# Kernel tuning notes

Measured on AMD Instinct MI355X. Metric: run time of the kernel, lower is better.

The kernel has to match this reference:

```python
import jax, jax.numpy as jnp
from jax import lax
import numpy as np

D_MODEL = 1024
BATCH = 8
SEQ = 4096
DEPTH = 4

GRID_W = 64
CTX_LEN = 256
N_MOD = 6
NORM_EPS = 1e-6
ATT_HEADS = 8
ATT_KV_HEADS = 2
HEAD_DIM = 64
WINDOW = 128
ATT_BLOCK = 128
ROPE_BASE = 10000.0
ROPE_PAIRS = HEAD_DIM // 4
ATT_Q = ATT_HEADS * HEAD_DIM
ATT_KV = ATT_KV_HEADS * HEAD_DIM
MLSTM_HEADS = 4
MLSTM_HEAD_DIM = 64
MLSTM_CHUNK = 64
M_W = MLSTM_HEADS * MLSTM_HEAD_DIM
M_GATES = 4 * MLSTM_HEADS
LRU_WIDTH = 256
LRU_BLOCKS = 4
LRU_BW = LRU_WIDTH // LRU_BLOCKS
LRU_C = 8.0
CONV_WIDTH = 4
CONV_LEFT = CONV_WIDTH // 2
D_IN = ATT_Q + 2 * ATT_KV + 4 * M_W + M_GATES + 2 * LRU_WIDTH
D_MIX = ATT_Q + M_W + LRU_WIDTH
D_FF = -(-8 * D_MODEL // (3 * 256)) * 256


def rms_norm(x, g):
    xf = x.astype(jnp.float32)
    y = xf * lax.rsqrt(jnp.mean(xf * xf, axis=-1, keepdims=True) + NORM_EPS)
    return (y * g.astype(jnp.float32)).astype(x.dtype)


def modulate(h, shift, scale):
    return h * (1 + scale) + shift


def flip_streams(a, n_ctx):
    return jnp.concatenate([a[:, :n_ctx][:, ::-1], a[:, n_ctx:][:, ::-1]], axis=1)


def rotate(x, cos, sin):
    x1, x2 = jnp.split(x, 2, axis=-1)
    cos, sin = cos.astype(x.dtype), sin.astype(x.dtype)
    return jnp.concatenate([x1 * cos - x2 * sin, x2 * cos + x1 * sin], axis=-1)


def rope_axial(x, rope):
    cos_r, sin_r, cos_c, sin_c = rope
    half = HEAD_DIM // 2
    return jnp.concatenate([rotate(x[..., :half], cos_r, sin_r), rotate(x[..., half:], cos_c, sin_c)], axis=-1)


def windowed_gqa(q_l, k_l, v_l, q_c, k_c, v_c, sink, rope, need_ctx):
    B, S, _ = q_l.shape
    n_ctx = k_c.shape[1]
    G = ATT_HEADS // ATT_KV_HEADS
    scale = HEAD_DIM ** -0.5
    f32 = jnp.float32
    q = rope_axial(q_l.reshape(B, S, ATT_HEADS, HEAD_DIM), rope) * scale
    k = rope_axial(k_l.reshape(B, S, ATT_KV_HEADS, HEAD_DIM), rope)
    v = v_l.reshape(B, S, ATT_KV_HEADS, HEAD_DIM)
    kc = k_c.reshape(B, n_ctx, ATT_KV_HEADS, HEAD_DIM)
    vc = v_c.reshape(B, n_ctx, ATT_KV_HEADS, HEAD_DIM)
    nb = S // ATT_BLOCK
    qb = q.reshape(B, nb, ATT_BLOCK, ATT_KV_HEADS, G, HEAD_DIM)

    def band(a):
        ap = jnp.pad(a, ((0, 0), (ATT_BLOCK, ATT_BLOCK), (0, 0), (0, 0)))
        ap = ap.reshape(B, nb + 2, ATT_BLOCK, ATT_KV_HEADS, HEAD_DIM)
        return jnp.concatenate([ap[:, :-2], ap[:, 1:-1], ap[:, 2:]], axis=2)

    kw, vw = band(k), band(v)
    blk = jnp.arange(nb)[:, None, None] * ATT_BLOCK
    qpos = blk + jnp.arange(ATT_BLOCK)[None, :, None]
    kpos = blk - ATT_BLOCK + jnp.arange(3 * ATT_BLOCK)[None, None, :]
    valid = (jnp.abs(qpos - kpos) <= WINDOW) & (kpos >= 0) & (kpos < S)
    s_loc = jnp.einsum('bnqkgd,bnskd->bnkgqs', qb, kw).astype(f32)
    s_loc = jnp.where(valid[None, :, None, None], s_loc, -jnp.inf)
    s_ctx = jnp.einsum('bnqkgd,bckd->bnkgqc', qb, kc).astype(f32)
    sink_h = sink.astype(f32).reshape(ATT_KV_HEADS, G, 1, 1)
    s_sink = jnp.broadcast_to(sink_h, s_loc.shape[:-1] + (1,))
    p = jax.nn.softmax(jnp.concatenate([s_loc, s_ctx, s_sink], axis=-1), axis=-1).astype(v.dtype)
    L = 3 * ATT_BLOCK
    o = (jnp.einsum('bnkgqs,bnskd->bnqkgd', p[..., :L], vw)
         + jnp.einsum('bnkgqc,bckd->bnqkgd', p[..., L:L + n_ctx], vc))
    out_l = o.reshape(B, S, ATT_Q)
    out_c = None
    if need_ctx:
        qc = q_c.reshape(B, n_ctx, ATT_KV_HEADS, G, HEAD_DIM) * scale
        s = jnp.einsum('bqkgd,bckd->bkgqc', qc, kc).astype(f32)
        s = jnp.concatenate([s, jnp.broadcast_to(sink_h, s.shape[:-1] + (1,))], axis=-1)
        pc = jax.nn.softmax(s, axis=-1).astype(vc.dtype)
        out_c = jnp.einsum('bkgqc,bckd->bqkgd', pc[..., :n_ctx], vc).reshape(B, n_ctx, ATT_Q)
    return out_l, out_c


def mlstm_chunkwise(q, k, v, log_i, log_f):
    B, T, H, dh = q.shape
    L = MLSTM_CHUNK
    N = T // L
    to_chunks = lambda a: jnp.moveaxis(a.reshape(B, N, L, H, -1), 3, 1)
    qc, kc, vc = to_chunks(q), to_chunks(k), to_chunks(v)
    li = jnp.moveaxis(log_i.reshape(B, N, L, H), 3, 1)
    lf = jnp.moveaxis(log_f.reshape(B, N, L, H), 3, 1)
    b = jnp.cumsum(lf, axis=-1)
    g = b[..., -1]
    a = g[..., None] - b + li
    m_loc = jnp.max(a, axis=-1)
    w = jnp.exp(a - m_loc[..., None])
    C_loc = jnp.einsum('bhnl,bhnld,bhnle->bhnde', w, kc, vc)
    n_loc = jnp.einsum('bhnl,bhnld->bhnd', w, kc)

    def step(carry, xs):
        C, n, m = carry
        g_j, m_j, C_j, n_j = xs
        m_new = jnp.maximum(g_j + m, m_j)
        f_prev = jnp.exp(g_j + m - m_new)
        f_loc = jnp.exp(m_j - m_new)
        C_new = f_prev[..., None, None] * C + f_loc[..., None, None] * C_j
        n_new = f_prev[..., None] * n + f_loc[..., None] * n_j
        return (C_new, n_new, m_new), (C, n, m)

    init = (jnp.zeros((B, H, dh, dh), q.dtype), jnp.zeros((B, H, dh), q.dtype), jnp.zeros((B, H), q.dtype))
    xs = (jnp.moveaxis(g, 2, 0), jnp.moveaxis(m_loc, 2, 0), jnp.moveaxis(C_loc, 2, 0), jnp.moveaxis(n_loc, 2, 0))
    _, (C0, n0, m0) = lax.scan(step, init, xs)
    C0, n0, m0 = jnp.moveaxis(C0, 0, 2), jnp.moveaxis(n0, 0, 2), jnp.moveaxis(m0, 0, 2)
    tril = jnp.tril(jnp.ones((L, L), dtype=bool))
    d_log = jnp.where(tril, b[..., :, None] - b[..., None, :] + li[..., None, :], -jnp.inf)
    m_inter = b + m0[..., None]
    m_t = jnp.maximum(jnp.max(d_log, axis=-1), m_inter)
    f_inter = jnp.exp(m_inter - m_t)
    s = jnp.einsum('bhntd,bhnsd->bhnts', qc, kc) * jnp.exp(d_log - m_t[..., None])
    num = (f_inter[..., None] * jnp.einsum('bhntd,bhnde->bhnte', qc, C0)
           + jnp.einsum('bhnts,bhnse->bhnte', s, vc))
    den = f_inter * jnp.einsum('bhntd,bhnd->bhnt', qc, n0) + jnp.sum(s, axis=-1)
    h = num / jnp.maximum(jnp.abs(den), jnp.exp(-m_t))[..., None]
    return jnp.moveaxis(h, 1, 3).reshape(B, T, H, dh)


def head_norm(h, g):
    mu = jnp.mean(h, axis=-1, keepdims=True)
    var = jnp.mean(jnp.square(h - mu), axis=-1, keepdims=True)
    y = (h - mu) * lax.rsqrt(var + NORM_EPS)
    return y.reshape(h.shape[0], h.shape[1], -1) * g.astype(jnp.float32)


def mlstm_mixer(q_l, k_l, v_l, o_l, g_l, q_c, k_c, v_c, o_c, g_c, gate_b, norm_g, need_ctx):
    n_ctx = q_c.shape[1]
    f32 = jnp.float32
    heads = lambda a: a.astype(f32).reshape(a.shape[0], a.shape[1], MLSTM_HEADS, MLSTM_HEAD_DIM)
    gates = lambda a: a.astype(f32).reshape(a.shape[0], a.shape[1], 4, MLSTM_HEADS) + gate_b.astype(f32)
    q = jnp.concatenate([heads(q_c), heads(q_l)], axis=1)
    k = jnp.concatenate([heads(k_c), heads(k_l)], axis=1) * (MLSTM_HEAD_DIM ** -0.5)
    v = jnp.concatenate([heads(v_c), heads(v_l)], axis=1)
    gt = jnp.concatenate([gates(g_c), gates(g_l)], axis=1)
    h_f = mlstm_chunkwise(q, k, v, gt[:, :, 0], jax.nn.log_sigmoid(gt[:, :, 1]))
    fl = lambda a: flip_streams(a, n_ctx)
    h_b = fl(mlstm_chunkwise(fl(q), fl(k), fl(v), fl(gt[:, :, 2]), fl(jax.nn.log_sigmoid(gt[:, :, 3]))))
    h = h_f + h_b
    finish = lambda hh, o: (jax.nn.sigmoid(o.astype(f32)) * head_norm(hh, norm_g)).astype(o.dtype)
    out_l = finish(h[:, n_ctx:], o_l)
    out_c = finish(h[:, :n_ctx], o_c) if need_ctx else None
    return out_l, out_c


def dwconv(x, w, b):
    T = x.shape[1]
    xp = jnp.pad(x, ((0, 0), (CONV_LEFT, CONV_WIDTH - 1 - CONV_LEFT), (0, 0)))
    return b + sum(w[j] * xp[:, j:j + T] for j in range(CONV_WIDTH))


def block_diag(x, w):
    B, T, _ = x.shape
    y = jnp.einsum('btni,nij->btnj', x.reshape(B, T, LRU_BLOCKS, LRU_BW), w)
    return y.reshape(B, T, LRU_WIDTH)


def linear_scan(a, u):
    def comb(lhs, rhs):
        al, ul = lhs
        ar, ur = rhs
        return al * ar, ar * ul + ur
    _, h = lax.associative_scan(comb, (a, u), axis=1)
    return h


def rglru_mixer(x_l, y_l, x_c, y_c, conv_w, conv_b, gate_w, gate_b, lam, need_ctx):
    n_ctx = x_c.shape[1]
    f32 = jnp.float32
    cw, cb = conv_w.astype(f32), conv_b.astype(f32)
    seq = jnp.concatenate([dwconv(x_c.astype(f32), cw, cb), dwconv(x_l.astype(f32), cw, cb)], axis=1)
    h = 0.0
    for d in range(2):
        r = jax.nn.sigmoid(block_diag(seq, gate_w[d, 0].astype(f32)) + gate_b[d, 0].astype(f32))
        i = jax.nn.sigmoid(block_diag(seq, gate_w[d, 1].astype(f32)) + gate_b[d, 1].astype(f32))
        log_a = -LRU_C * r * jax.nn.softplus(-lam[d].astype(f32))
        a = jnp.exp(log_a)
        u = jnp.sqrt(-jnp.expm1(2.0 * log_a)) * (i * seq)
        if d == 0:
            h = h + linear_scan(a, u)
        else:
            h = h + flip_streams(linear_scan(flip_streams(a, n_ctx), flip_streams(u, n_ctx)), n_ctx)
    out_l = (h[:, n_ctx:] * jax.nn.gelu(y_l.astype(f32))).astype(x_l.dtype)
    out_c = (h[:, :n_ctx] * jax.nn.gelu(y_c.astype(f32))).astype(x_c.dtype) if need_ctx else None
    return out_l, out_c


def token_mixers(p_l, p_c, rope, sink, m_gate_b, m_norm, conv_w, conv_b, lru_w, lru_b, lru_lam, need_ctx):
    sizes = [ATT_Q, ATT_KV, ATT_KV, M_W, M_W, M_W, M_W, M_GATES, LRU_WIDTH, LRU_WIDTH]
    pts = np.cumsum(sizes)[:-1].tolist()
    aq, ak, av, mq, mk, mv, mo, mg, rx, ry = jnp.split(p_l, pts, axis=-1)
    cq, ck, cv, cmq, cmk, cmv, cmo, cmg, crx, cry = jnp.split(p_c, pts, axis=-1)
    att_l, att_c = windowed_gqa(aq, ak, av, cq, ck, cv, sink, rope, need_ctx)
    mem_l, mem_c = mlstm_mixer(mq, mk, mv, mo, mg, cmq, cmk, cmv, cmo, cmg, m_gate_b, m_norm, need_ctx)
    rec_l, rec_c = rglru_mixer(rx, ry, crx, cry, conv_w, conv_b, lru_w, lru_b, lru_lam, need_ctx)
# ... rest of the reference not shown
```

## Files before the change

### kernel.hip

```cpp
#include <hip/hip_runtime.h>
#include <hip/hip_cooperative_groups.h>
#include <cstdio>
#include <cstdint>
namespace cg = cooperative_groups;
namespace pg8 {
#define PG8_LAS __attribute__((address_space(3)))
typedef unsigned short bf16_t;
typedef short bf16x8 __attribute__((ext_vector_type(8)));
typedef float f32x4 __attribute__((ext_vector_type(4)));
typedef unsigned u32x4 __attribute__((ext_vector_type(4)));
constexpr int BM = 256, BK = 64, HALF = 128, HTB = HALF * BK * 2  , STAGE_BYTES = 8 * HTB, NXCD = 8, WGM = 8;

__host__ __device__ __forceinline__ int lds_byte(int r, int c) { const int st = (r >> 4) * 2 + (c >> 5), rr = r & 15, cc = c & 31, ob = rr * 64 + cc * 2; return st * 1024 + (ob ^ (((ob >> 9) & 1) << 5)); }
__host__ __device__ __forceinline__ void stage_rc(int b, int& R, int& C) { const int st = b / 1024, sb = b % 1024, swz = sb ^ (((sb >> 9) & 1) << 5); R = (st >> 1) * 16 + swz / 64; C = (st & 1) * 32 + (swz % 64) / 2; }
__host__ __device__ __forceinline__ int perm32(int rho) { const int n = rho >> 4, i = rho & 15; return 8 * (i >> 2) + 4 * n + (i & 3); }

struct Unit { int pm, pn; };
struct Gemm { const bf16_t* A; const bf16_t* Bt; int M, N, K; };

struct StaticOrder {
    int nM, nN, nwg, G, c, skipc;
    __host__ __device__ void init(int M, int N, int G_, int c_, int skipc_ = 0) { nM = skipc_ ? (M / BM) / 17 * 16 : M / BM; nN = N / BM; nwg = nM * nN; G = G_; c = c_; skipc = skipc_; }
    __host__ __device__ bool next(int i, Unit& u) const {
        const long L = (long)i * G + c; if (L >= nwg) return false;
// ... 131 lines not shown

namespace pg8 {
struct EpiStore {
    static constexpr bool PERM = true, AFTER_DRAIN = false;
    bf16_t* O; int ldc;
    __device__ __forceinline__ void operator()(const f32x4 (&acc)[2][2][4][2], const Unit& u, int wr, int wc, int fr, int fq) const {
        const int row0 = u.pm * BM + wr * 64 + fr; const int col0 = u.pn * BM + wc * 32 + 8 * fq;
#pragma unroll
        for (int ai = 0; ai < 2; ++ai)
#pragma unroll
            for (int m = 0; m < 4; ++m) { bf16_t* rowp = O + (size_t)(row0 + ai * HALF + m * 16) * ldc + col0;
#pragma unroll
                for (int bj = 0; bj < 2; ++bj) { const f32x4 v0 = acc[ai][bj][m][0], v1 = acc[ai][bj][m][1];
                    u32x4 w; w.x = cvt_pk_bf16(v0[0], v0[1]); w.y = cvt_pk_bf16(v0[2], v0[3]); w.z = cvt_pk_bf16(v1[0], v1[1]); w.w = cvt_pk_bf16(v1[2], v1[3]);
                    *(u32x4*)(rowp + bj * HALF) = w; } }
    }
};
struct EpiSwiglu {
    static constexpr bool PERM = true, AFTER_DRAIN = false;
    bf16_t* O; int ldc;
    __device__ __forceinline__ void operator()(const f32x4 (&acc)[2][2][4][2], const Unit& u, int wr, int wc, int fr, int fq) const {
        const int row0 = u.pm * BM + wr * 64 + fr; const int col0 = u.pn * HALF + wc * 32 + 8 * fq;
#pragma unroll
        for (int ai = 0; ai < 2; ++ai)
#pragma unroll
            for (int m = 0; m < 4; ++m) { bf16_t* rowp = O + (size_t)(row0 + ai * HALF + m * 16) * ldc + col0;
                float h[8];
#pragma unroll
                for (int n = 0; n < 2; ++n)
#pragma unroll
                    for (int i = 0; i < 4; ++i) { const float g = acc[ai][0][m][n][i], up = acc[ai][1][m][n][i]; h[n * 4 + i] = g * __builtin_amdgcn_rcpf(1.f + __expf(-g)) * up; }
                u32x4 w; w.x = cvt_pk_bf16(h[0], h[1]); w.y = cvt_pk_bf16(h[2], h[3]); w.z = cvt_pk_bf16(h[4], h[5]); w.w = cvt_pk_bf16(h[6], h[7]);
                *(u32x4*)rowp = w; }
    }
};
}

using pg8::bf16_t; using pg8::bf16x8; using pg8::f32x4; using pg8::u32x4;
typedef float f32x16 __attribute__((ext_vector_type(16)));
typedef unsigned u32x2 __attribute__((ext_vector_type(2)));
#define DI __device__ __forceinline__
#define LDSFENCE() asm volatile("s_waitcnt lgkmcnt(0)" ::: "memory")
#define MFMA16(a, b, c) __builtin_amdgcn_mfma_f32_16x16x32_bf16((a), (b), (c), 0, 0, 0)
#define MFMA32(a, b, c) __builtin_amdgcn_mfma_f32_32x32x16_bf16((a), (b), (c), 0, 0, 0)

constexpr int DM = 1024, NB = 8, SL = 4096, NC = 256, TT = SL + NC, MR = NB * TT, DEPTH = 4;
constexpr int DIN = 2320, DINP = 2304, DFF = 2816;
constexpr int NCH = TT / 64, NCH32 = TT / 32;
constexpr int C_AQ = 0, C_AK = 512, C_AV = 640, C_MQ = 768, C_MK = 1024, C_MV = 1280, C_MO = 1536, C_RX = 1792, C_RY = 2048;
constexpr int MIX_ATT = 0, MIX_M = 512, MIX_R = 768;
constexpr float EPS = 1e-6f;
constexpr int NTHR = 512;
constexpr int RG = 5;
constexpr int LDS_BYTES = 147456;

constexpr size_t MiB = 1u << 20;
constexpr size_t WS_WIN = 0, WS_WOUT = 18 * MiB, WS_WF1 = 26 * MiB, WS_WF2 = 70 * MiB;
constexpr size_t WS_MOD = 92 * MiB, WS_ROPE = 93 * MiB, WS_LW = 93 * MiB + 512 * 1024, WS_GS = 94 * MiB, WS_MS = 94 * MiB + 256 * 1024, WS_M0 = 94 * MiB + 512 * 1024;
constexpr size_t WS_NLOC = 95 * MiB, WS_N0 = 97 * MiB, WS_LAGG = 99 * MiB, WS_CARRY = 104 * MiB, WS_GATES = 107 * MiB, WS_XC = 110 * MiB, WS_BAR = 119 * MiB;
constexpr size_t WS_ACT = 120 * MiB, WS_Y = 188 * MiB, WS_C0 = WS_Y, WS_CLOC = 256 * MiB, WS_P = 324 * MiB, WS_END = 511 * MiB;

struct Params {
    const float *x, *c, *ctx, *c_ctx, *w_ada, *b_ada, *norm_gain, *w_in, *w_out, *attn_sink, *mgate_b, *mnorm, *conv_w, *conv_b, *lru_w, *lru_b, *lru_lam, *w_f1, *w_f2;
    float* out; unsigned char* ws; int ph_lo, ph_hi;
};

DI float bf2f(unsigned short v) { return __uint_as_float((unsigned)v << 16); }
DI unsigned short f2bf(float f) { unsigned u = __float_as_uint(f); return (unsigned short)((u + 0x7fffu + ((u >> 16) & 1u)) >> 16); }
typedef __bf16 bf16x2_hw __attribute__((ext_vector_type(2)));
typedef float f32x2_hw __attribute__((ext_vector_type(2)));
DI unsigned pk2(float lo, float hi) { const f32x2_hw v = {lo, hi}; const bf16x2_hw b = __builtin_convertvector(v, bf16x2_hw); return __builtin_bit_cast(unsigned, b); }
DI void unpack8(const u32x4& v, float* f) {
    f[0] = __uint_as_float(v.x << 16); f[1] = __uint_as_float(v.x & 0xffff0000u); f[2] = __uint_as_float(v.y << 16); f[3] = __uint_as_float(v.y & 0xffff0000u);
    f[4] = __uint_as_float(v.z << 16); f[5] = __uint_as_float(v.z & 0xffff0000u); f[6] = __uint_as_float(v.w << 16); f[7] = __uint_as_float(v.w & 0xffff0000u);
}
DI u32x4 pack8(const float* f) { u32x4 w; w.x = pk2(f[0], f[1]); w.y = pk2(f[2], f[3]); w.z = pk2(f[4], f[5]); w.w = pk2(f[6], f[7]); return w; }
DI float wsum(float v) {
#pragma unroll
    for (int o = 32; o; o >>= 1) v += __shfl_xor(v, o);
    return v;
}
DI float wmaxf(float v) {
#pragma unroll
    for (int o = 32; o; o >>= 1) v = fmaxf(v, __shfl_xor(v, o));
    return v;
}
DI float frcp(float x) { return __builtin_amdgcn_rcpf(x); }
DI float sigmoidf_(float x) { return frcp(1.f + __expf(-x)); }
DI float logsigmoidf_(float x) { return fminf(x, 0.f) - log1pf(__expf(-fabsf(x))); }
DI float softplusf_(float x) { return fmaxf(x, 0.f) + log1pf(__expf(-fabsf(x))); }
DI float gelu_tanh(float y) { const float z = 0.7978845608028654f * (y + 0.044715f * y * y * y); const float th = 1.f - 2.f * frcp(__expf(2.f * z) + 1.f); return 0.5f * y * (1.f + th); }
DI float neg_expm1(float x) { const float pl = -x * (1.f + x * (0.5f + x * (0.16666667f + x * (0.041666668f + x * 0.008333334f)))); const float ex = 1.f - __expf(x); return x > -0.25f ? pl : ex; }
DI int crow(int reg, int h) { return (reg & 3) + 8 * (reg >> 2) + 4 * h; }

DI void transpose_tile(const float* src, int ldw, int k0, int srccol0, bf16_t* dst, int ldk, int dstrow0, float* tile) {
    int tid_l = threadIdx.x; asm volatile("" : "+v"(tid_l)); const int tid = tid_l;
    __syncthreads();
#pragma unroll
    for (int i = 0; i < 8; ++i) { const int kk = (tid >> 6) + 8 * i, nn = tid & 63; tile[kk * 65 + nn] = __builtin_nontemporal_load(&src[(size_t)(k0 + kk) * ldw + srccol0 + nn]); }
    __syncthreads();
    const int nn = tid >> 3, kg = tid & 7; float f[8];
#pragma unroll
    for (int j = 0; j < 8; ++j) f[j] = tile[(kg * 8 + j) * 65 + nn];
    *(u32x4*)(dst + (size_t)(dstrow0 + nn) * ldk + k0 + kg * 8) = pack8(f);
}

DI void convert_layer(const Params& p, unsigned char* lds, int l, int first, int nblk) {
    unsigned char* ws = p.ws; asm volatile("" : "+s"(ws));
    float* ldsf = (float*)lds;
    bf16_t* WIN = (bf16_t*)(ws + WS_WIN); bf16_t* WOUT = (bf16_t*)(ws + WS_WOUT); bf16_t* WF1 = (bf16_t*)(ws + WS_WF1); bf16_t* WF2 = (bf16_t*)(ws + WS_WF2);
    const int me = (int)blockIdx.x - first; if (me < 0) return;
    for (int it = me; it < 2944; it += nblk) {
        int rem = it;
        if (rem < 576) { const int kt = rem / 36, nt = rem % 36, dr = nt * 64, sc = dr < 1792 ? dr : dr + 16;
            transpose_tile(p.w_in + (size_t)l * 1024 * DIN, DIN, kt * 64, sc, WIN + (size_t)l * DINP * 1024, 1024, dr, ldsf); }
        else if (rem < 832) { rem -= 576; const int kt = rem / 16, nt = rem % 16;
            transpose_tile(p.w_out + (size_t)l * 1024 * 1024, 1024, kt * 64, nt * 64, WOUT + (size_t)l * 1024 * 1024, 1024, nt * 64, ldsf); }
        else if (rem < 2240) { rem -= 832; const int kt = rem / 88, nt = rem % 88, dr = nt * 64, tl = dr / 256, wi = dr % 256, sc = wi < 128 ? tl * 128 + wi : DFF + tl * 128 + wi - 128;
            transpose_tile(p.w_f1 + (size_t)l * 1024 * 2 * DFF, 2 * DFF, kt * 64, sc, WF1 + (size_t)l * 2 * DFF * 1024, 1024, dr, ldsf); }
        else { rem -= 2240; const int kt = rem / 16, nt = rem % 16;
            transpose_tile(p.w_f2 + (size_t)l * DFF * 1024, 1024, kt * 64, nt * 64, WF2 + (size_t)l * 1024 * DFF, DFF, nt * 64, ldsf); }
    }
}

DI void phase_setup(const Params& p, unsigned char* lds) {
    int tid_l = threadIdx.x; asm volatile("" : "+v"(tid_l)); const int tid = tid_l, G = gridDim.x, bid = blockIdx.x;
    unsigned char* ws = p.ws; asm volatile("" : "+s"(ws));
    float* ldsf = (float*)lds;
    {
        float* sl = ldsf;
        float* red = ldsf + 9 * 1024;
        for (int i = tid; i < 9 * 1024; i += NTHR) { const int bb = i >> 10, k = i & 1023; const float v = bb < 8 ? p.c[bb * 1024 + k] : p.c_ctx[k]; sl[i] = v / (1.f + __expf(-v)); }
        __syncthreads();
        float* MOD = (float*)(ws + WS_MOD);
        for (int it = bid; it < 4 * 192; it += G) {
            const int l = it / 192, n0 = (it % 192) * 32, cc = tid & 31, kg = tid >> 5;
            float acc[9];
#pragma unroll
            for (int bb = 0; bb < 9; ++bb) acc[bb] = 0.f;
            const float* wp = p.w_ada + ((size_t)l * 1024 + kg * 64) * 6144 + n0 + cc;
#pragma unroll 1
            for (int k0 = 0; k0 < 64; k0 += 16) { float w[16];
#pragma unroll
                for (int k = 0; k < 16; ++k) w[k] = __builtin_nontemporal_load(&wp[(size_t)(k0 + k) * 6144]);
#pragma unroll
                for (int k = 0; k < 16; ++k)
#pragma unroll
                    for (int bb = 0; bb < 9; ++bb) acc[bb] += sl[bb * 1024 + kg * 64 + k0 + k] * w[k]; }
#pragma unroll
            for (int bb = 0; bb < 9; ++bb) red[(kg * 9 + bb) * 32 + cc] = acc[bb];
            __syncthreads();
            if (tid < 288) { const int bb = tid >> 5; float s = p.b_ada[l * 6144 + n0 + cc];
                for (int q = 0; q < 16; ++q) s += red[(q * 9 + bb) * 32 + cc];
                MOD[((size_t)l * 9 + bb) * 6144 + n0 + cc] = s; }
            __syncthreads();
        }
    }
    convert_layer(p, lds, 0, 0, G);
    {
        bf16_t* LW = (bf16_t*)(ws + WS_LW);
        for (int m = bid; m < 64; m += G) transpose_tile(p.lru_w + (size_t)m * 4096, 64, 0, 0, LW + (size_t)m * 4096, 64, 0, ldsf);
    }
    if (bid == G - 1) {
        float* ROPE = (float*)(ws + WS_ROPE);
        for (int i = tid; i < 1024; i += NTHR) { const int pos = i >> 4, fi = i & 15; const float fr = exp2f(-(float)fi * (13.287712379549449f / 16.f)); const float ang = (float)pos * fr;
            const float n = rintf(ang * 0.15915494309189535f); float r = fmaf(-n, 6.28125f, ang); r = fmaf(-n, 1.9353071795864769e-3f, r);
            ROPE[2 * i] = cosf(r); ROPE[2 * i + 1] = sinf(r); }
    }
}

DI void phase_rows(const Params& p, unsigned char* lds, int l, int kind, float brs = 1.f) {
    int tid_l = threadIdx.x; asm volatile("" : "+v"(tid_l)); const int tid = tid_l, lane = tid & 63, wave = __builtin_amdgcn_readfirstlane(tid >> 6);
    unsigned char* ws = p.ws; asm volatile("" : "+s"(ws));
    const float* MOD = (const float*)(ws + WS_MOD);
    bf16_t* ACT = (bf16_t*)(ws + WS_ACT); const bf16_t* Y = (const bf16_t*)(ws + WS_Y); float* XC = (float*)(ws + WS_XC); float* GATES = (float*)(ws + WS_GATES);
    float* wgT = (float*)lds;
    const bool src_in = (l == 0 && kind <= 1);
    const bool has_br = !(kind == 0 && l == 0);
    const int lb = (kind == 0) ? l - 1 : l;
    const int gi_br = (kind == 1) ? 1 : 3, mi_br = (kind == 1) ? 2 : 5;
    const int gi_pre = (kind == 0) ? 0 : 2, mi_sh = (kind == 0) ? 0 : 3;
    __syncthreads();
    if (kind == 0) {
        const float* wsrc = p.w_in + (size_t)l * 1024 * DIN + 1792;
#pragma unroll 1
        for (int i0 = tid; i0 < 16384; i0 += 8 * NTHR) { float wv[8];
#pragma unroll
            for (int u = 0; u < 8; ++u) { const int i = i0 + u * NTHR; wv[u] = wsrc[(size_t)(i >> 4) * DIN + (i & 15)]; }
#pragma unroll
            for (int u = 0; u < 8; ++u) { const int i = i0 + u * NTHR; wgT[(i & 15) * 1028 + (i >> 4)] = wv[u]; } }
        __syncthreads();
    }
    const int wg = blockIdx.x * 8 + wave, nwv = gridDim.x * 8;
#pragma unroll 1
    for (int r0 = wg; r0 < MR; r0 += RG * nwv) {
        int rr_[RG]; bool ok[RG]; size_t xoff[RG]; bool isc[RG]; int bb[RG];
        float xv[RG][4][4]; u32x2 yraw[RG][4];
#pragma unroll
        for (int q = 0; q < RG; ++q) {
            int r = r0 + q * nwv; ok[q] = r < MR; if (!ok[q]) r = r0;
            const int b = r / TT, t = r - b * TT; isc[q] = t < NC; bb[q] = isc[q] ? 8 : b; rr_[q] = r;
            if ((kind == 2 || (kind == 1 && l == DEPTH - 1)) && isc[q]) ok[q] = false;
            xoff[q] = isc[q] ? ((size_t)b * NC + t) * DM : ((size_t)b * SL + (t - NC)) * DM;
            const float* xs = src_in ? (isc[q] ? p.ctx + xoff[q] : p.x + xoff[q]) : (isc[q] ? XC + xoff[q] : p.out + xoff[q]);
#pragma unroll
            for (int i = 0; i < 4; ++i) { const f32x4 v = __builtin_nontemporal_load((const f32x4*)(xs + 4 * lane + 256 * i)); xv[q][i][0] = v.x; xv[q][i][1] = v.y; xv[q][i][2] = v.z; xv[q][i][3] = v.w; }
            if (has_br) { const bf16_t* yr = Y + (size_t)r * DM;
#pragma unroll
                for (int i = 0; i < 4; ++i) yraw[q][i] = __builtin_nontemporal_load((const u32x2*)(yr + 4 * lane + 256 * i)); }
        }
#pragma unroll
        for (int q = 0; q < RG; ++q) {
            const int r = rr_[q];
            if (has_br) {
                float yv[4][4]; float ss = 0.f;
#pragma unroll
                for (int i = 0; i < 4; ++i) { const u32x2 v = yraw[q][i];
                    yv[i][0] = __uint_as_float(v.x << 16); yv[i][1] = __uint_as_float(v.x & 0xffff0000u); yv[i][2] = __uint_as_float(v.y << 16); yv[i][3] = __uint_as_float(v.y & 0xffff0000u);
#pragma unroll
                    for (int c = 0; c < 4; ++c) ss += yv[i][c] * yv[i][c]; }
                ss = wsum(ss); const float rs = brs * rsqrtf(ss * (1.f / 1024.f) + EPS);
                const float* gain = p.norm_gain + (size_t)(lb * 4 + gi_br) * 1024; const float* gate = MOD + ((size_t)(lb * 9 + bb[q]) * 6 + mi_br) * 1024;
                float* xd = isc[q] ? XC + xoff[q] : p.out + xoff[q];
#pragma unroll
                for (int i = 0; i < 4; ++i) { const float4 gv = *(const float4*)(gain + 4 * lane + 256 * i); const float4 mv = *(const float4*)(gate + 4 * lane + 256 * i);
                    xv[q][i][0] += mv.x * (yv[i][0] * rs * gv.x); xv[q][i][1] += mv.y * (yv[i][1] * rs * gv.y); xv[q][i][2] += mv.z * (yv[i][2] * rs * gv.z); xv[q][i][3] += mv.w * (yv[i][3] * rs * gv.w);
                    if (ok[q]) __builtin_nontemporal_store((f32x4){xv[q][i][0], xv[q][i][1], xv[q][i][2], xv[q][i][3]}, (f32x4*)(xd + 4 * lane + 256 * i)); }
            }
            if (kind != 2) {
                float ss = 0.f;
#pragma unroll
                for (int i = 0; i < 4; ++i)
#pragma unroll
                    for (int c = 0; c < 4; ++c) ss += xv[q][i][c] * xv[q][i][c];
                ss = wsum(ss); const float rs = rsqrtf(ss * (1.f / 1024.f) + EPS);
                const float* gain = p.norm_gain + (size_t)(l * 4 + gi_pre) * 1024; const float* sh = MOD + ((size_t)(l * 9 + bb[q]) * 6 + mi_sh) * 1024; const float* sc = sh + 1024;
                float hv[4][4];
#pragma unroll
                for (int i = 0; i < 4; ++i) { const float4 gv = *(const float4*)(gain + 4 * lane + 256 * i); const float4 sv = *(const float4*)(sh + 4 * lane + 256 * i); const float4 cv = *(const float4*)(sc + 4 * lane + 256 * i);
                    hv[i][0] = xv[q][i][0] * rs * gv.x * (1.f + cv.x) + sv.x; hv[i][1] = xv[q][i][1] * rs * gv.y * (1.f + cv.y) + sv.y; hv[i][2] = xv[q][i][2] * rs * gv.z * (1.f + cv.z) + sv.z; hv[i][3] = xv[q][i][3] * rs * gv.w * (1.f + cv.w) + sv.w;
                    u32x2 o; o.x = pk2(hv[i][0], hv[i][1]); o.y = pk2(hv[i][2], hv[i][3]); if (ok[q]) *(u32x2*)(ACT + (size_t)r * DM + 4 * lane + 256 * i) = o; }
                if (kind == 0) {
#pragma unroll
                    for (int i = 0; i < 4; ++i)
#pragma unroll
                        for (int c = 0; c < 4; ++c) xv[q][i][c] = hv[i][c];
                }
            }
        }
        if (kind == 0) {
#pragma unroll 1
            for (int j0 = 0; j0 < 4; ++j0) {
                float a[RG][4];
#pragma unroll
                for (int q = 0; q < RG; ++q)
#pragma unroll
                    for (int jj = 0; jj < 4; ++jj) a[q][jj] = 0.f;
#pragma unroll
                for (int jj = 0; jj < 4; ++jj)
#pragma unroll
                    for (int i = 0; i < 4; ++i) { const float4 w = *(const float4*)(wgT + (4 * j0 + jj) * 1028 + 4 * lane + 256 * i);
#pragma unroll
                        for (int q = 0; q < RG; ++q) a[q][jj] += xv[q][i][0] * w.x + xv[q][i][1] * w.y + xv[q][i][2] * w.z + xv[q][i][3] * w.w; }
#pragma unroll
                for (int q = 0; q < RG; ++q) {
                    { const bool hi = (lane & 32) != 0;
#pragma unroll
                      for (int i = 0; i < 2; ++i) { const float send = hi ? a[q][i] : a[q][i + 2], keep = hi ? a[q][i + 2] : a[q][i]; a[q][i] = keep + __shfl_xor(send, 32); } }
                    { const bool hi = (lane & 16) != 0; const float send = hi ? a[q][0] : a[q][1], keep = hi ? a[q][1] : a[q][0]; a[q][0] = keep + __shfl_xor(send, 16); }
                    a[q][0] += __shfl_xor(a[q][0], 8); a[q][0] += __shfl_xor(a[q][0], 4); a[q][0] += __shfl_xor(a[q][0], 2); a[q][0] += __shfl_xor(a[q][0], 1);
                    if (ok[q] && (lane & 15) == 0) GATES[(size_t)rr_[q] * 16 + 4 * j0 + (lane >> 4)] = a[q][0];
                }
            }
        }
    }
}

DI void attn_unit(const Params& p, unsigned char* lds, int l, int b, int qb64, int kvh, bool isctx) {
    int tid_l = threadIdx.x; asm volatile("" : "+v"(tid_l)); const int tid = tid_l, lane = tid & 63, wave = __builtin_amdgcn_readfirstlane(tid >> 6);
    const int g = wave >> 1, half = wave & 1, head = kvh * 4 + g, hh = lane >> 5, ql = lane & 31;
    unsigned char* ws = p.ws; asm volatile("" : "+s"(ws));
    const bf16_t* P = (const bf16_t*)(ws + WS_P); bf16_t* MIX = (bf16_t*)(ws + WS_ACT); const float* rope = (const float*)(ws + WS_ROPE);
    bf16_t* Ks = (bf16_t*)lds;
    bf16_t* Vt = (bf16_t*)(lds + 18432);
    const size_t rowb = (size_t)b * TT;
    const int qpos = qb64 * 64 + half * 32 + ql;
    const int tq = (isctx ? 0 : NC) + qpos;
    const int kb0 = qb64 >> 1;
    constexpr float LOG2E = 1.4426950408889634f;
    bf16x8 qf[4];
    {
        const bf16_t* qp = P + (rowb + tq) * DINP + C_AQ + head * 64 + 8 * hh;
        float f[4][8];
#pragma unroll
        for (int kk = 0; kk < 4; ++kk) { const u32x4 raw = __builtin_nontemporal_load((const u32x4*)(qp + 16 * kk)); unpack8(raw, f[kk]); }
        if (!isctx) { const int rr = qpos >> 6, cc = qpos & 63;
#pragma unroll
            for (int j = 0; j < 8; ++j) { const int i = 8 * hh + j; const float2 r1 = *(const float2*)(rope + (rr * 16 + i) * 2), r2 = *(const float2*)(rope + (cc * 16 + i) * 2);
                float x1 = f[0][j], x2 = f[1][j]; f[0][j] = x1 * r1.x - x2 * r1.y; f[1][j] = x2 * r1.x + x1 * r1.y;
                x1 = f[2][j]; x2 = f[3][j]; f[2][j] = x1 * r2.x - x2 * r2.y; f[3][j] = x2 * r2.x + x1 * r2.y; } }
#pragma unroll
        for (int kk = 0; kk < 4; ++kk) {
#pragma unroll
            for (int j = 0; j < 8; ++j) f[kk][j] *= 0.125f * LOG2E;
            qf[kk] = __builtin_bit_cast(bf16x8, pack8(f[kk])); }
    }
    const float sink = p.attn_sink[l * 8 + head] * LOG2E;
    float mrun = sink, lsum = hh == 0 ? 1.f : 0.f;
    f32x16 O[2];
#pragma unroll
    for (int c = 0; c < 2; ++c)
#pragma unroll
        for (int i = 0; i < 16; ++i) O[c][i] = 0.f;

    const int skey = tid >> 2, spart = tid & 3, sc = (spart & 1) + (spart >> 1) * 4;
    u32x4 pra, prb, pv0, pv1;
    int ti = 0;
#define ATT_TILE_ROW(ti_) ((ti_) < 2 ? (ti_) * 128 : NC + (kb0 + (ti_) - 3) * 128)
#define ATT_LOAD(ti_) do { const bf16_t* kp_ = P + (rowb + ATT_TILE_ROW(ti_) + skey) * DINP + C_AK + kvh * 64; pra = *(const u32x4*)(kp_ + 8 * sc); prb = *(const u32x4*)(kp_ + 8 * (sc + 2)); \
        const bf16_t* vp_ = P + (rowb + ATT_TILE_ROW(ti_) + skey) * DINP + C_AV + kvh * 64 + spart * 16; pv0 = *(const u32x4*)vp_; pv1 = *(const u32x4*)(vp_ + 8); } while (0)
    ATT_LOAD(0);
#pragma unroll 1
    while (ti < 5) {
        const bool kctx = ti < 2; const int kb = kb0 + ti - 3; const int kt0 = ATT_TILE_ROW(ti);
        int tn = ti + 1;
        if (isctx) { if (tn >= 2) tn = 5; } else { if (tn == 2 && kb0 == 0) tn = 3; if (tn == 4 && kb0 == 31) tn = 5; }
        __syncthreads();
        {
            u32x4 ra = pra, rb = prb;
            if (!kctx) { float fa[8], fb[8]; unpack8(ra, fa); unpack8(rb, fb); const int pos = kt0 - NC + skey, tp = sc < 2 ? pos >> 6 : pos & 63, ib = 8 * (sc & 1);
#pragma unroll
                for (int j = 0; j < 8; ++j) { const float2 cs = *(const float2*)(rope + (tp * 16 + ib + j) * 2); const float x1 = fa[j], x2 = fb[j]; fa[j] = x1 * cs.x - x2 * cs.y; fb[j] = x2 * cs.x + x1 * cs.y; }
                ra = pack8(fa); rb = pack8(fb); }
            *(u32x4*)(Ks + skey * 72 + 8 * sc) = ra; *(u32x4*)(Ks + skey * 72 + 8 * (sc + 2)) = rb;
            const unsigned vv[8] = {pv0.x, pv0.y, pv0.z, pv0.w, pv1.x, pv1.y, pv1.z, pv1.w};
#pragma unroll
            for (int e = 0; e < 8; ++e) { Vt[(spart * 16 + 2 * e) * 136 + skey] = (bf16_t)(vv[e] & 0xffffu); Vt[(spart * 16 + 2 * e + 1) * 136 + skey] = (bf16_t)(vv[e] >> 16); }
        }
        if (tn < 5) ATT_LOAD(tn);
        __syncthreads();
        const bool domask = (!kctx) && (ti != 3);
        int k2lo = 0, k2hi = 2;
        if (!kctx) { if (ti == 2 && (qb64 & 1)) k2lo = 1; if (ti == 4 && !(qb64 & 1)) k2hi = 1; }
#pragma unroll 1
        for (int k2 = k2lo; k2 < k2hi; ++k2) {
            f32x16 s[2];
#pragma unroll
            for (int ks = 0; ks < 2; ++ks) {
#pragma unroll
                for (int i = 0; i < 16; ++i) s[ks][i] = 0.f;
#pragma unroll
                for (int kk = 0; kk < 4; ++kk) { const bf16x8 ka = *(const bf16x8*)(Ks + (64 * k2 + 32 * ks + ql) * 72 + 16 * kk + 8 * hh); s[ks] = MFMA32(ka, qf[kk], s[ks]); }
            }
            if (domask) {
#pragma unroll
                for (int ks = 0; ks < 2; ++ks)
#pragma unroll
                    for (int i = 0; i < 16; ++i) { const int kpos = kb * 128 + 64 * k2 + 32 * ks + crow(i, hh); const int dd = qpos - kpos; if (dd > 128 || dd < -128) s[ks][i] = -INFINITY; } }
            float tmax = fmaxf(s[0][0], s[1][0]);
#pragma unroll
            for (int i = 1; i < 16; ++i) tmax = fmaxf(tmax, fmaxf(s[0][i], s[1][i]));
            tmax = fmaxf(tmax, __shfl_xor(tmax, 32));
            const float mnew = fmaxf(mrun, tmax), alpha = __builtin_amdgcn_exp2f(mrun - mnew); mrun = mnew;
            float psum = 0.f;
#pragma unroll
            for (int ks = 0; ks < 2; ++ks)
#pragma unroll
                for (int i = 0; i < 16; ++i) { s[ks][i] = __builtin_amdgcn_exp2f(s[ks][i] - mnew); psum += s[ks][i]; }
            lsum = lsum * alpha + psum;
#pragma unroll
            for (int dt = 0; dt < 2; ++dt)
#pragma unroll
                for (int i = 0; i < 16; ++i) O[dt][i] *= alpha;
#pragma unroll
            for (int ks = 0; ks < 2; ++ks)
#pragma unroll
                for (int st = 0; st < 2; ++st) {
                    u32x4 pw; pw.x = pk2(s[ks][8 * st], s[ks][8 * st + 1]); pw.y = pk2(s[ks][8 * st + 2], s[ks][8 * st + 3]); pw.z = pk2(s[ks][8 * st + 4], s[ks][8 * st + 5]); pw.w = pk2(s[ks][8 * st + 6], s[ks][8 * st + 7]);
                    const bf16x8 pb = __builtin_bit_cast(bf16x8, pw);
#pragma unroll
                    for (int dt = 0; dt < 2; ++dt) { const bf16_t* vr = Vt + (32 * dt + ql) * 136 + 64 * k2 + 32 * ks + 16 * st + 4 * hh;
                        const u32x2 a0 = *(const u32x2*)vr, a1 = *(const u32x2*)(vr + 8); u32x4 aw; aw.x = a0.x; aw.y = a0.y; aw.z = a1.x; aw.w = a1.y;
                        O[dt] = MFMA32(__builtin_bit_cast(bf16x8, aw), pb, O[dt]); }
                }
        }
        ti = tn;
    }
#undef ATT_LOAD
#undef ATT_TILE_ROW
    {
        const float ltot = lsum + __shfl_xor(lsum, 32), inv = frcp(ltot);
        bf16_t* op = MIX + (rowb + tq) * DM + MIX_ATT + head * 64;
#pragma unroll
// ... 383 lines not shown
}

#define LAS __attribute__((address_space(3)))
#define XB_TMO      128
#define XB_XCNT(j)  (256  + 64 * (j))
#define XB_XSUB(j)  (1280 + 64 * (j))
#define XB_XGEN(j)  (2304 + 64 * (j))
#define XB_TOP      3328
#define XB_TOPGEN   3392
#define XCD_BAR_WORDS 3456
#define XB_SPIN_CAP (1u << 18)

__device__ __forceinline__ unsigned xb_ld(unsigned* p)              { return __hip_atomic_load(p, __ATOMIC_RELAXED, __HIP_MEMORY_SCOPE_AGENT); }
__device__ __forceinline__ unsigned xb_add(unsigned* p, unsigned v) { return __hip_atomic_fetch_add(p, v, __ATOMIC_RELAXED, __HIP_MEMORY_SCOPE_AGENT); }
__device__ __forceinline__ unsigned xb_xcc_id() { return (unsigned)__builtin_amdgcn_s_getreg((3 << 11) | 20) & 0xFu; }
#define XB_SPIN(cond, bar) do { unsigned _sp = 0; while (cond) { __builtin_amdgcn_s_sleep(1); \
    if ((++_sp & 255u) == 0u) { if (xb_ld(&(bar)[XB_TMO])) break; if (_sp > XB_SPIN_CAP) { atomicAdd(&(bar)[XB_TMO], 1u); break; } } } } while (0)

struct XcdBarrier {
    unsigned* bar; unsigned x;
    volatile LAS unsigned* st;
};

__device__ __forceinline__ XcdBarrier xcd_barrier_post(unsigned* bar, volatile LAS unsigned* st) {
    XcdBarrier b; b.bar = bar; b.x = xb_xcc_id(); b.st = st;
    if (threadIdx.x == 0) (void)xb_add(&bar[XB_XCNT(b.x)], 1u);
    return b;
}
__device__ __forceinline__ void xcd_barrier_complete(unsigned* bar, unsigned x, unsigned& nloc, unsigned& nx) {
    const unsigned G = gridDim.x * gridDim.y * gridDim.z;
    unsigned sum, cnt, mine, sp = 0u;
    for (;;) {
        sum = 0u; cnt = 0u; mine = 0u;
#pragma unroll
        for (unsigned j = 0; j < 16; ++j) { const unsigned c = xb_ld(&bar[XB_XCNT(j)]); sum += c; cnt += (c > 0u) ? 1u : 0u; mine = (j == x) ? c : mine; }
        if (sum == G) break;
        __builtin_amdgcn_s_sleep(1);
        if ((++sp & 255u) == 0u) { if (xb_ld(&bar[XB_TMO])) break; if (sp > XB_SPIN_CAP) { atomicAdd(&bar[XB_TMO], 1u); break; } }
    }
    nloc = mine > 0u ? mine : 1u; nx = cnt > 0u ? cnt : 1u;
}

__device__ __forceinline__ void xcd_barrier(const XcdBarrier& b) {
    asm volatile("s_waitcnt vmcnt(0)" ::: "memory");
    __syncthreads();
    if (threadIdx.x == 0) {
        unsigned* bar = b.bar;
        __builtin_amdgcn_s_waitcnt(0);
        unsigned nloc = b.st[0], nx = b.st[1];
        if (nloc == 0u) { xcd_barrier_complete(bar, b.x, nloc, nx); b.st[0] = nloc; b.st[1] = nx; }
        const unsigned old = xb_add(&bar[XB_XSUB(b.x)], 1u);
        const unsigned gen = old / nloc;
        if (old + 1u == (gen + 1u) * nloc) {
            __builtin_amdgcn_fence(__ATOMIC_RELEASE, "agent");
            asm volatile("s_waitcnt vmcnt(0)" ::: "memory");
            const unsigned og = xb_add(&bar[XB_TOP], 1u);
            const unsigned tg = og / nx;
            if (og + 1u == (tg + 1u) * nx) xb_add(&bar[XB_TOPGEN], 1u);
            else XB_SPIN(xb_ld(&bar[XB_TOPGEN]) == tg, bar);
            __builtin_amdgcn_fence(__ATOMIC_ACQUIRE, "agent");
            xb_add(&bar[XB_XGEN(b.x)], 1u);
            asm volatile("s_waitcnt vmcnt(0)" ::: "memory");
        } else {
            XB_SPIN(xb_ld(&bar[XB_XGEN(b.x)]) == gen, bar);
            __builtin_amdgcn_fence(__ATOMIC_ACQUIRE, "agent");
            asm volatile("s_waitcnt vmcnt(0)" ::: "memory");
        }
    }
    __syncthreads();
}

typedef const volatile __attribute__((address_space(4))) Params* KParamsPtr;
DI Params kload() { KParamsPtr kp = (KParamsPtr)__builtin_amdgcn_kernarg_segment_ptr(); Params q;
    q.x = (const float*)kp->x;
    q.c = (const float*)kp->c;
    q.ctx = (const float*)kp->ctx;
    q.c_ctx = (const float*)kp->c_ctx;
    q.w_ada = (const float*)kp->w_ada;
    q.b_ada = (const float*)kp->b_ada;
    q.norm_gain = (const float*)kp->norm_gain;
    q.w_in = (const float*)kp->w_in;
    q.w_out = (const float*)kp->w_out;
    q.attn_sink = (const float*)kp->attn_sink;
    q.mgate_b = (const float*)kp->mgate_b;
    q.mnorm = (const float*)kp->mnorm;
    q.conv_w = (const float*)kp->conv_w;
    q.conv_b = (const float*)kp->conv_b;
    q.lru_w = (const float*)kp->lru_w;
    q.lru_b = (const float*)kp->lru_b;
    q.lru_lam = (const float*)kp->lru_lam;
    q.w_f1 = (const float*)kp->w_f1;
    q.w_f2 = (const float*)kp->w_f2;
    q.out = (float*)kp->out; q.ws = (unsigned char*)kp->ws; q.ph_lo = 0; q.ph_hi = 0; return q; }

__global__ void __launch_bounds__(NTHR, 2) fwd_kernel(Params p) {
    extern __shared__ __attribute__((aligned(16))) unsigned char lds[];
    cg::grid_group grid = cg::this_grid();
    const int lo = p.ph_lo, hi = p.ph_hi;
    volatile LAS unsigned* bst = (volatile LAS unsigned*)((LAS unsigned char*)lds + (LDS_BYTES - 64));
    if (threadIdx.x < 16) bst[threadIdx.x] = 0u;
    __syncthreads();
    (void)xcd_barrier_post((unsigned*)(p.ws + WS_BAR), bst);
    if (lo > 1000) grid.sync();
#ifndef ENMASK
#define ENMASK 0xffff
#endif
#define EN(b) ((ENMASK >> (b)) & 1)
#ifndef DUPMASK
#define DUPMASK 0
#endif
#define REP(b) for (int rep_ = 0; rep_ < 1 + ((DUPMASK >> (b)) & 1); ++rep_)
#define IN(k) (lo <= (k) && (k) < hi)
#ifndef DUPMASK
#define DUPMASK 0
#endif
#define SEAM(k) do { if (IN(k) && IN((k) + 1)) { XcdBarrier xb_; xb_.bar = (unsigned*)(((KParamsPtr)__builtin_amdgcn_kernarg_segment_ptr())->ws + WS_BAR); xb_.x = xb_xcc_id(); xb_.st = (volatile LAS unsigned*)((LAS unsigned char*)lds + (LDS_BYTES - 64)); xcd_barrier(xb_); if ((DUPMASK >> 15) & 1) xcd_barrier(xb_); } } while (0)
#define LAUNDER() const Params q = kload(); int l = l0; unsigned char* ws = q.ws; int G = gridDim.x, bid = blockIdx.x; asm volatile("" : "+s"(l), "+s"(ws), "+s"(G), "+s"(bid))
    if (EN(0) && IN(0)) REP(0) { const Params q = kload(); phase_setup(q, lds); }
    SEAM(0);
#pragma unroll 1
    for (int l0 = 0; l0 < DEPTH; ++l0) {
        const int pb = 1 + 9 * l0;
        if (EN(1) && IN(pb + 0)) REP(1) { LAUNDER(); phase_rows(q, lds, l, 0, rep_ ? 0.f : 1.f); }
        SEAM(pb + 0);
        if (EN(2) && IN(pb + 1)) REP(2) { LAUNDER(); pg8::Gemm g{(bf16_t*)(ws + WS_ACT), (const bf16_t*)(ws + WS_WIN) + (size_t)l * DINP * 1024, MR, DINP, 1024}; pg8::StaticOrder S; S.init(MR, DINP, G, bid); pg8::EpiStore E{(bf16_t*)(ws + WS_P), DINP};
            pg8::gemm_phase<pg8::EpiStore, pg8::StaticOrder, true, true>((PG8_LAS unsigned char*)lds, g, S, E); }
        SEAM(pb + 1);
        if (IN(pb + 2)) REP(3) { LAUNDER();
            const bool need_ctx = l < DEPTH - 1;
            const int nA = 1024 + (need_ctx ? 64 : 0), nM = NB * NCH;
#pragma unroll 1
            for (int u = bid; u < nA + nM; u += G) {
                if (u < 1024) { if (EN(3)) REP(16) attn_unit(q, lds, l, u >> 7, (u >> 1) & 63, u & 1, false); }
                else if (u < nA) { const int v = u - 1024; if (EN(12)) attn_unit(q, lds, l, v >> 3, (v >> 1) & 3, v & 1, true); }
                else { const int v = u - nA; if (EN(10)) REP(10) mlstm_local_unit(q, lds, l, v / NCH, v % NCH); }
            }
            __syncthreads();
            { int tidw = threadIdx.x; asm volatile("" : "+v"(tidw)); const int wave = __builtin_amdgcn_readfirstlane(tidw >> 6), lane = tidw & 63;
              { const int W = G * 8, wr = ((bid + 96) % G) * 8 + wave, nU = NB * NCH32 * 4, nFull = (nU / W) * W;
#pragma unroll 1
                for (int wu = wr; wu < nFull; wu += W) { const int v = wu >> 2; if (EN(9)) REP(9) lru_wave_unit<false>(q, lds + wave * 12800, l, v / NCH32, v % NCH32, wu & 3, lane); }
                if (wr < 2 * (nU - nFull)) { const int wu = nFull + (wr >> 1), v = wu >> 2; if (EN(9)) REP(9) lru_wave_unit<false>(q, lds + wave * 12800, l, v / NCH32, v % NCH32, wu & 3, lane, 1 << (wr & 1)); } } }
        }
        SEAM(pb + 2);
        if (EN(4) && IN(pb + 3)) REP(4) { LAUNDER();
#pragma unroll 1
            for (int u = bid; u < 512 + NB; u += G) { if (u >= NB) mlstm_scan_unit(q, lds, u - NB); else lru_scan_unit(q, u); } }
        SEAM(pb + 3);
        if (IN(pb + 4)) REP(5) { LAUNDER();
            { int tidw = threadIdx.x; asm volatile("" : "+v"(tidw)); const int wave = __builtin_amdgcn_readfirstlane(tidw >> 6), lane = tidw & 63;
              const int nMW = NB * NCH * 4, nLW = NB * NCH32 * 4;
              const int W = G * 8, w = bid * 8 + wave;
              if (W == 2048) {
                  int m0 = -1, m1 = -1, l0 = 0, nl = 0;
                  if (w < 1152) { m0 = w; l0 = 2 * w; nl = 2; }
                  else if (w < 1664) { const int i = w - 1152; m0 = 1152 + 2 * i; m1 = m0 + 1; l0 = 2304 + i; nl = 1; }
                  else { const int i = w - 1664; l0 = 2816 + 4 * i; nl = 4; }
                  if (m0 >= 0) { const int v = m0 >> 2; if (EN(5)) REP(13) mlstm_out_wave_unit(q, lds + wave * 17920, l, v / NCH, v % NCH, m0 & 3, lane); }
                  if (m1 >= 0) { const int v = m1 >> 2; if (EN(5)) mlstm_out_wave_unit(q, lds + wave * 17920, l, v / NCH, v % NCH, m1 & 3, lane); }
#pragma unroll 1
                  for (int k = 0; k < nl; ++k) { const int u = l0 + k, v = u >> 2; if (EN(11)) REP(14) lru_wave_unit<true>(q, lds + wave * 17920, l, v / NCH32, v % NCH32, u & 3, lane); }
              } else {
#pragma unroll 1
              for (int wu = w; wu < nMW + nLW; wu += W) {
                  if (wu < nMW) { const int v = wu >> 2; if (EN(5)) REP(13) mlstm_out_wave_unit(q, lds + wave * 17920, l, v / NCH, v % NCH, wu & 3, lane); }
                  else { const int w2 = wu - nMW, v = w2 >> 2; if (EN(11)) REP(14) lru_wave_unit<true>(q, lds + wave * 17920, l, v / NCH32, v % NCH32, w2 & 3, lane); } } } }
        }
        SEAM(pb + 4);
        if (EN(6) && IN(pb + 5)) REP(6) { LAUNDER(); __syncthreads(); pg8::Gemm g{(bf16_t*)(ws + WS_ACT), (const bf16_t*)(ws + WS_WOUT) + (size_t)l * 1024 * 1024, MR, 1024, 1024}; pg8::StaticOrder S; S.init(MR, 1024, G, bid, l == DEPTH - 1); pg8::EpiStore E{(bf16_t*)(ws + WS_Y), 1024};
            pg8::gemm_phase<pg8::EpiStore, pg8::StaticOrder, true, true>((PG8_LAS unsigned char*)lds, g, S, E); }
        SEAM(pb + 5);
        if (EN(1) && IN(pb + 6)) for (int rep_ = 0; rep_ < 1 + (((DUPMASK >> 1) & 1) && l0 > 0); ++rep_) { LAUNDER(); phase_rows(q, lds, l, 1, rep_ ? 0.f : 1.f); }
        SEAM(pb + 6);
        if (EN(7) && IN(pb + 7)) REP(7) { LAUNDER(); pg8::Gemm g{(bf16_t*)(ws + WS_ACT), (const bf16_t*)(ws + WS_WF1) + (size_t)l * 2 * DFF * 1024, MR, 2 * DFF, 1024}; pg8::StaticOrder S; S.init(MR, 2 * DFF, G, bid, l == DEPTH - 1); pg8::EpiSwiglu E{(bf16_t*)(ws + WS_P), DFF};
            pg8::gemm_phase<pg8::EpiSwiglu, pg8::StaticOrder, true, true>((PG8_LAS unsigned char*)lds, g, S, E); }
        SEAM(pb + 7);
        if (EN(8) && IN(pb + 8)) REP(8) { LAUNDER(); pg8::Gemm g{(bf16_t*)(ws + WS_P), (const bf16_t*)(ws + WS_WF2) + (size_t)l * 1024 * DFF, MR, 1024, DFF}; pg8::StaticOrder S; S.init(MR, 1024, G, bid, l == DEPTH - 1); pg8::EpiStore E{(bf16_t*)(ws + WS_Y), 1024};
            pg8::gemm_phase<pg8::EpiStore, pg8::StaticOrder, true, true>((PG8_LAS unsigned char*)lds, g, S, E);
            if (rep_ == 0 && l < DEPTH - 1) { __syncthreads(); convert_layer(q, lds, l + 1, 32, G - 32); } }
        SEAM(pb + 8);
    }
    if (EN(1) && IN(37)) { const Params q = kload(); int l = 3; asm volatile("" : "+s"(l)); phase_rows(q, lds, l, 2); }
#undef IN
#undef SEAM
}

#ifndef MK_PER_PHASE
#define MK_PER_PHASE 0
#endif
constexpr int N_PHASES = 38;

extern "C" void kernel_launch(void* const* d_in, const int* in_sizes, int n_in, void* d_out, int out_size, void* d_ws, size_t ws_size, hipStream_t stream) {
    static int grid = 0;
    if (grid == 0) {
        if (n_in != 19 || ws_size < WS_END) { fprintf(stderr, "kernel_launch: unexpected n_in %d or ws_size %zu (need %zu)\n", n_in, ws_size, (size_t)WS_END); grid = -1; return; }
        if (hipFuncSetAttribute((const void*)fwd_kernel, hipFuncAttributeMaxDynamicSharedMemorySize, LDS_BYTES) != hipSuccess) { fprintf(stderr, "kernel_launch: hipFuncSetAttribute failed\n"); grid = -1; return; }
        int dev = 0, cus = 0, per_cu = 0;
        hipGetDevice(&dev); hipDeviceGetAttribute(&cus, hipDeviceAttributeMultiprocessorCount, dev);
        hipOccupancyMaxActiveBlocksPerMultiprocessor(&per_cu, (const void*)fwd_kernel, NTHR, LDS_BYTES);
        if (per_cu < 1) { fprintf(stderr, "kernel_launch: occupancy query says %d blocks per CU\n", per_cu); per_cu = 1; }
        (void)hipGetLastError();
        grid = cus;
    }
    if (grid < 0) return;
    Params p{};
    const float** pp = (const float**)&p;
    for (int i = 0; i < 19; ++i) pp[i] = (const float*)d_in[i];
    p.out = (float*)d_out; p.ws = (unsigned char*)d_ws;
#if MK_PER_PHASE
    for (int k = 0; k < N_PHASES; ++k) { p.ph_lo = k; p.ph_hi = k + 1; hipLaunchKernelGGL(fwd_kernel, dim3(grid), dim3(NTHR), LDS_BYTES, stream, p); }
#else
    p.ph_lo = 0; p.ph_hi = N_PHASES;
    if (hipMemsetAsync((char*)d_ws + WS_BAR, 0, 16384, stream) != hipSuccess) { fprintf(stderr, "kernel_launch: memset failed\n"); return; }
    void* args[] = {&p};
    hipError_t e = hipLaunchCooperativeKernel((const void*)fwd_kernel, dim3(grid), dim3(NTHR), args, LDS_BYTES, stream);
    if (e != hipSuccess) fprintf(stderr, "cooperative launch failed: %s (grid %d)\n", hipGetErrorString(e), grid);
#endif
}
```

Baseline: 5.860 ms.

## Fold norm gains into adaLN modulation vectors and rebalance phase-4 wave assignment

```diff
diff --git a/kernel.hip b/kernel.hip
--- a/kernel.hip
+++ b/kernel.hip
@@ -307,6 +307,8 @@
             __syncthreads();
             if (tid < 288) { const int bb = tid >> 5; float s = p.b_ada[l * 6144 + n0 + cc];
                 for (int q = 0; q < 16; ++q) s += red[(q * 9 + bb) * 32 + cc];
+                const int ci = n0 >> 10, col = (n0 & 1023) + cc; const float* ng = p.norm_gain + (size_t)l * 4 * 1024;
+                if (ci == 1) s = ng[col] * (1.f + s); else if (ci == 2) s = s * ng[1024 + col]; else if (ci == 4) s = ng[2048 + col] * (1.f + s); else if (ci == 5) s = s * ng[3072 + col];
                 MOD[((size_t)l * 9 + bb) * 6144 + n0 + cc] = s; }
             __syncthreads();
         }
@@ -338,12 +340,7 @@
     __syncthreads();
     if (kind == 0) {
         const float* wsrc = p.w_in + (size_t)l * 1024 * DIN + 1792;
-#pragma unroll 1
-        for (int i0 = tid; i0 < 16384; i0 += 8 * NTHR) { float wv[8];
-#pragma unroll
-            for (int u = 0; u < 8; ++u) { const int i = i0 + u * NTHR; wv[u] = wsrc[(size_t)(i >> 4) * DIN + (i & 15)]; }
-#pragma unroll
-            for (int u = 0; u < 8; ++u) { const int i = i0 + u * NTHR; wgT[(i & 15) * 1028 + (i >> 4)] = wv[u]; } }
+        for (int i = tid; i < 16384; i += NTHR) { const int k = i >> 4, j = i & 15; wgT[j * 1028 + k] = wsrc[(size_t)k * DIN + j]; }
         __syncthreads();
     }
     const int wg = blockIdx.x * 8 + wave, nwv = gridDim.x * 8;
@@ -375,11 +372,11 @@
 #pragma unroll
                     for (int c = 0; c < 4; ++c) ss += yv[i][c] * yv[i][c]; }
                 ss = wsum(ss); const float rs = brs * rsqrtf(ss * (1.f / 1024.f) + EPS);
-                const float* gain = p.norm_gain + (size_t)(lb * 4 + gi_br) * 1024; const float* gate = MOD + ((size_t)(lb * 9 + bb[q]) * 6 + mi_br) * 1024;
+                const float* gate = MOD + ((size_t)(lb * 9 + bb[q]) * 6 + mi_br) * 1024;
                 float* xd = isc[q] ? XC + xoff[q] : p.out + xoff[q];
 #pragma unroll
-                for (int i = 0; i < 4; ++i) { const float4 gv = *(const float4*)(gain + 4 * lane + 256 * i); const float4 mv = *(const float4*)(gate + 4 * lane + 256 * i);
-                    xv[q][i][0] += mv.x * (yv[i][0] * rs * gv.x); xv[q][i][1] += mv.y * (yv[i][1] * rs * gv.y); xv[q][i][2] += mv.z * (yv[i][2] * rs * gv.z); xv[q][i][3] += mv.w * (yv[i][3] * rs * gv.w);
+                for (int i = 0; i < 4; ++i) { const float4 mv = *(const float4*)(gate + 4 * lane + 256 * i);
+                    xv[q][i][0] += mv.x * (yv[i][0] * rs); xv[q][i][1] += mv.y * (yv[i][1] * rs); xv[q][i][2] += mv.z * (yv[i][2] * rs); xv[q][i][3] += mv.w * (yv[i][3] * rs);
                     if (ok[q]) __builtin_nontemporal_store((f32x4){xv[q][i][0], xv[q][i][1], xv[q][i][2], xv[q][i][3]}, (f32x4*)(xd + 4 * lane + 256 * i)); }
             }
             if (kind != 2) {
@@ -389,11 +386,11 @@
 #pragma unroll
                     for (int c = 0; c < 4; ++c) ss += xv[q][i][c] * xv[q][i][c];
                 ss = wsum(ss); const float rs = rsqrtf(ss * (1.f / 1024.f) + EPS);
-                const float* gain = p.norm_gain + (size_t)(l * 4 + gi_pre) * 1024; const float* sh = MOD + ((size_t)(l * 9 + bb[q]) * 6 + mi_sh) * 1024; const float* sc = sh + 1024;
+                const float* sh = MOD + ((size_t)(l * 9 + bb[q]) * 6 + mi_sh) * 1024; const float* sc = sh + 1024;
                 float hv[4][4];
 #pragma unroll
-                for (int i = 0; i < 4; ++i) { const float4 gv = *(const float4*)(gain + 4 * lane + 256 * i); const float4 sv = *(const float4*)(sh + 4 * lane + 256 * i); const float4 cv = *(const float4*)(sc + 4 * lane + 256 * i);
-                    hv[i][0] = xv[q][i][0] * rs * gv.x * (1.f + cv.x) + sv.x; hv[i][1] = xv[q][i][1] * rs * gv.y * (1.f + cv.y) + sv.y; hv[i][2] = xv[q][i][2] * rs * gv.z * (1.f + cv.z) + sv.z; hv[i][3] = xv[q][i][3] * rs * gv.w * (1.f + cv.w) + sv.w;
+                for (int i = 0; i < 4; ++i) { const float4 sv = *(const float4*)(sh + 4 * lane + 256 * i); const float4 cv = *(const float4*)(sc + 4 * lane + 256 * i);
+                    hv[i][0] = xv[q][i][0] * rs * cv.x + sv.x; hv[i][1] = xv[q][i][1] * rs * cv.y + sv.y; hv[i][2] = xv[q][i][2] * rs * cv.z + sv.z; hv[i][3] = xv[q][i][3] * rs * cv.w + sv.w;
                     u32x2 o; o.x = pk2(hv[i][0], hv[i][1]); o.y = pk2(hv[i][2], hv[i][3]); if (ok[q]) *(u32x2*)(ACT + (size_t)r * DM + 4 * lane + 256 * i) = o; }
                 if (kind == 0) {
 #pragma unroll
@@ -1083,14 +1080,13 @@
               const int nMW = NB * NCH * 4, nLW = NB * NCH32 * 4;
               const int W = G * 8, w = bid * 8 + wave;
               if (W == 2048) {
-                  int m0 = -1, m1 = -1, l0 = 0, nl = 0;
-                  if (w < 1152) { m0 = w; l0 = 2 * w; nl = 2; }
-                  else if (w < 1664) { const int i = w - 1152; m0 = 1152 + 2 * i; m1 = m0 + 1; l0 = 2304 + i; nl = 1; }
-                  else { const int i = w - 1664; l0 = 2816 + 4 * i; nl = 4; }
-                  if (m0 >= 0) { const int v = m0 >> 2; if (EN(5)) REP(13) mlstm_out_wave_unit(q, lds + wave * 17920, l, v / NCH, v % NCH, m0 & 3, lane); }
-                  if (m1 >= 0) { const int v = m1 >> 2; if (EN(5)) mlstm_out_wave_unit(q, lds + wave * 17920, l, v / NCH, v % NCH, m1 & 3, lane); }
-#pragma unroll 1
-                  for (int k = 0; k < nl; ++k) { const int u = l0 + k, v = u >> 2; if (EN(11)) REP(14) lru_wave_unit<true>(q, lds + wave * 17920, l, v / NCH32, v % NCH32, u & 3, lane); }
+#pragma unroll 1
+                  for (int u = (w + 128) & 2047; u < nMW; u += 2048) { const int v = u >> 2; if (EN(5)) REP(13) mlstm_out_wave_unit(q, lds + wave * 17920, l, v / NCH, v % NCH, u & 3, lane); }
+#pragma unroll 1
+                  for (int k = 0; k < 3; ++k) {
+                      int u = -1;
+                      if (w < 1920) { if (k < 2) u = 2 * w + k; else if (w < 384) u = 3968 + w; } else if (k == 0) u = 3840 + (w - 1920);
+                      if (u >= 0 && u < nLW) { const int v = u >> 2; if (EN(11)) REP(14) lru_wave_unit<true>(q, lds + wave * 17920, l, v / NCH32, v % NCH32, u & 3, lane); } }
               } else {
 #pragma unroll 1
               for (int wu = w; wu < nMW + nLW; wu += W) {
```

Result: no change. 5.764 ms (-1.6%).
